# Kernel optimization log

Measured on AMD Instinct MI355X. Metric: run time of the kernel, lower is better.

## Reference

```python
import jax
import jax.numpy as jnp
from jax import lax

D_MODEL = 1024
BATCH = 2
SEQ = 8192
DEPTH = 1

GRID_W = 64
CTX_LEN = 256
N_DIR = 2
RET_HEADS = 4
RET_DK = 128
RET_DV = 128
RET_WIDTH = RET_HEADS * RET_DV
RET_CHUNK = 128
RWKV_HEADS = 8
RWKV_N = 64
RWKV_WIDTH = RWKV_HEADS * RWKV_N
DECAY_LORA = 32
AAA_LORA = 32
GATE_LORA = 96
D_FF = 2816
N_MOD = 9
ROPE_BASE = 10000.0
NORM_EPS = 1e-6
RET_GN_EPS = 1e-5
RWKV_GN_EPS = 64e-5
IN_SPLITS = (RET_WIDTH, 2 * RET_WIDTH, 3 * RET_WIDTH, 4 * RET_WIDTH,
             4 * RET_WIDTH + RWKV_WIDTH, 4 * RET_WIDTH + 2 * RWKV_WIDTH, 4 * RET_WIDTH + 3 * RWKV_WIDTH,
             4 * RET_WIDTH + 3 * RWKV_WIDTH + D_MODEL)
IN_WIDTH = 4 * RET_WIDTH + 3 * RWKV_WIDTH + 2 * D_MODEL


def rms_norm(x, g):
    xf = x.astype(jnp.float32)
    y = xf * lax.rsqrt(jnp.mean(xf * xf, axis=-1, keepdims=True) + NORM_EPS)
    return (y * g.astype(jnp.float32)).astype(x.dtype)


def modulate(t, shift, scale):
    return t * (1.0 + scale) + shift


def swiglu(t, w_gate, w_up, w_down):
    return (jax.nn.silu(t @ w_gate) * (t @ w_up)) @ w_down


def split_heads(t, n_heads):
    return t.reshape(t.shape[:-1] + (n_heads, t.shape[-1] // n_heads))


def head_norm(y, eps):
    mu = jnp.mean(y, axis=-1, keepdims=True)
    var = jnp.mean(jnp.square(y - mu), axis=-1, keepdims=True)
    return (y - mu) * lax.rsqrt(var + eps)


def centred_shift(z):
    zp = jnp.pad(z, ((0, 0), (1, 1), (0, 0)))
    return 0.5 * (zp[:, :-2] + zp[:, 2:])


def axial_rope(t, rows, cols):
    half = t.shape[-1] // 2
    n_freq = half // 2
    inv = ROPE_BASE ** (-jnp.arange(n_freq, dtype=jnp.float32) / n_freq)

    def rot(z, pos):
        ang = pos.astype(jnp.float32)[:, None] * inv[None, :]
        cos = jnp.cos(ang)[None, :, None, :]
        sin = jnp.sin(ang)[None, :, None, :]
        z1, z2 = z[..., :n_freq], z[..., n_freq:]
        return jnp.concatenate([z1 * cos - z2 * sin, z1 * sin + z2 * cos], axis=-1)

    return jnp.concatenate([rot(t[..., :half], rows), rot(t[..., half:], cols)], axis=-1)


def retention_chunks(q, k, v, log_gamma, state0):
    nd, bsz, length, nh, _ = q.shape
    n_chunks = length // RET_CHUNK
    idx = jnp.arange(RET_CHUNK)
    diff = idx[:, None] - idx[None, :]
    mask = diff[None] >= jnp.arange(nd)[:, None, None]
    lg = log_gamma[:, :, None, None]
    expo = jnp.where(mask[:, None], diff.astype(jnp.float32)[None, None], 0.0)
    intra = jnp.where(mask[:, None], jnp.exp(expo * lg), 0.0)
    idx_f = idx.astype(jnp.float32)
    dq = jnp.exp((idx_f + 1.0)[None, None, :] * log_gamma[:, :, None])
    dkk = jnp.exp((RET_CHUNK - 1.0 - idx_f)[None, None, :] * log_gamma[:, :, None])
    dq_t = jnp.swapaxes(dq, 1, 2)[:, None, :, :, None]
    dk_t = jnp.swapaxes(dkk, 1, 2)[:, None, :, :, None]
    dchunk = jnp.exp(RET_CHUNK * log_gamma)[:, None, :, None, None]

    def to_chunks(t):
        return jnp.moveaxis(t.reshape(nd, bsz, n_chunks, RET_CHUNK, nh, t.shape[-1]), 2, 0)

    def step(state, inp):
        qc, kc, vc = inp
        s = jnp.einsum('zbihd,zbjhd->zbhij', qc, kc) * intra[:, None]
        y = (jnp.einsum('zbhij,zbjhe->zbihe', s, vc)
             + jnp.einsum('zbihd,zbhde->zbihe', qc * dq_t, state))
        state = dchunk * state + jnp.einsum('zbjhd,zbjhe->zbhde', kc * dk_t, vc)
        return state, y

    state, ys = lax.scan(step, state0, (to_chunks(q), to_chunks(k), to_chunks(v)))
    y = jnp.moveaxis(ys, 0, 2).reshape(nd, bsz, length, nh, v.shape[-1])
    return y, state


def retention_segment(q, k, v, log_gamma, state0):
    both = lambda t: jnp.stack([t, jnp.flip(t, 1)])
    y, state = retention_chunks(both(q), both(k), both(v), log_gamma, state0)
    return y[0] + jnp.flip(y[1], 1), state


def retention_readout(y, g_raw):
    bsz, length = y.shape[:2]
    return jax.nn.silu(g_raw.astype(jnp.float32)) * head_norm(y, RET_GN_EPS).reshape(bsz, length, RET_WIDTH)


def rwkv_prepare(u, pr, pk, pv, mu_rkv, mu_x, w0, w1, w2, a0, a1, a2, k_k, k_a):
    f32 = jnp.float32
    u, pr, pk, pv = (t.astype(f32) for t in (u, pr, pk, pv))
    r = pr + mu_rkv[0] * (centred_shift(pr) - pr)
    k = pk + mu_rkv[1] * (centred_shift(pk) - pk)
    v = pv + mu_rkv[2] * (centred_shift(pv) - pv)
    du = centred_shift(u) - u
    xw = u + mu_x[0] * du
    xa = u + mu_x[1] * du
    xg = u + mu_x[2] * du
    w_pre = w0[:, None, None, :] + jnp.einsum('zblr,zrc->zblc', jnp.tanh(jnp.einsum('bld,zdr->zblr', xw, w1)), w2)
    decay = jnp.exp(-jnp.exp(-jax.nn.softplus(-w_pre) - 0.5))
    a = jax.nn.sigmoid(a0[:, None, None, :] + jnp.einsum('zblr,zrc->zblc', jnp.einsum('bld,zdr->zblr', xa, a1), a2))
    kk = split_heads(k * k_k, RWKV_HEADS)
    kk = (kk / jnp.maximum(jnp.sqrt(jnp.sum(kk * kk, axis=-1, keepdims=True)), 1e-12)).reshape(k.shape)
    k_eff = k[None] * (1.0 + (a - 1.0) * k_a)
    b_vec = kk[None] * a
    per_dir = lambda t: split_heads(jnp.stack([t[0], jnp.flip(t[1], 1)]), RWKV_HEADS)
    shared = lambda t: split_heads(jnp.stack([t, jnp.flip(t, 1)]), RWKV_HEADS)
    scan_in = (shared(r), per_dir(decay), per_dir(k_eff), shared(v), shared(-kk), per_dir(b_vec))
    return scan_in, r, k_eff[0], v, xg


def rwkv7_scan(r, w, k, v, a, b, state0):
    is_fwd = (jnp.arange(N_DIR) == 0)[:, None, None, None]

    def step(s, inp):
        rt, wt, kt, vt, at, bt = inp
        sa = jnp.einsum('zbhvk,zbhk->zbhv', s, at)
        s_new = s * wt[..., None, :] + sa[..., :, None] * bt[..., None, :] + vt[..., :, None] * kt[..., None, :]
        y = jnp.where(is_fwd, jnp.einsum('zbhvk,zbhk->zbhv', s_new, rt), jnp.einsum('zbhvk,zbhk->zbhv', s, rt))
        return s_new, y

    xs = tuple(jnp.moveaxis(t, 2, 0) for t in (r, w, k, v, a, b))
    state, ys = lax.scan(step, state0, xs)
    y = jnp.moveaxis(ys, 0, 2)
    return y[0] + jnp.flip(y[1], 1), state


def rwkv_readout(y, r, k, v, xg, g1, g2, r_k, ln_w, ln_b):
    bsz, length = y.shape[:2]
    yn = head_norm(y, RWKV_GN_EPS).reshape(bsz, length, RWKV_WIDTH) * ln_w + ln_b
    bonus = jnp.sum(split_heads(r * k, RWKV_HEADS) * r_k, axis=-1, keepdims=True) * split_heads(v, RWKV_HEADS)
    g = jax.nn.sigmoid(xg @ g1) @ g2
    return (yn + bonus.reshape(bsz, length, RWKV_WIDTH)) * g


def parallel_mixer(uc, ul, rows, cols, w_in, ret_decay_logit, w_ret_o, mu_rkv, mu_x, w0, w1, w2, a0, a1, a2,
                   g1, g2, k_k, k_a, r_k, ln_w, ln_b, w_rwkv_o, w_out, with_ctx_out):
    f32 = jnp.float32
    bsz = ul.shape[0]
    dt = ul.dtype
    c_q, c_k, c_v, c_g, c_r, c_rk, c_rv, c_gret, c_grw = jnp.split(uc @ w_in, IN_SPLITS, axis=-1)
    l_q, l_k, l_v, l_g, l_r, l_rk, l_rv, l_gret, l_grw = jnp.split(ul @ w_in, IN_SPLITS, axis=-1)

    log_gamma = jax.nn.log_sigmoid(ret_decay_logit.astype(f32))
    k_scale = RET_DK ** -0.5
    hd = lambda t: split_heads(t.astype(f32), RET_HEADS)
    ret_state0 = jnp.zeros((N_DIR, bsz, RET_HEADS, RET_DK, RET_DV), f32)
    y_ret_c, ret_state_c = retention_segment(hd(c_q), hd(c_k) * k_scale, hd(c_v), log_gamma, ret_state0)
    y_ret_l, _ = retention_segment(axial_rope(hd(l_q), rows, cols), axial_rope(hd(l_k), rows, cols) * k_scale,
                                   hd(l_v), log_gamma, ret_state_c)

    lora = (mu_rkv, mu_x, w0, w1, w2, a0, a1, a2, k_k, k_a)
    scan_c, r_c, k_c, v_c, xg_c = rwkv_prepare(uc, c_r, c_rk, c_rv, *lora)
    scan_l, r_l, k_l, v_l, xg_l = rwkv_prepare(ul, l_r, l_rk, l_rv, *lora)
    rw_state0 = jnp.zeros((N_DIR, bsz, RWKV_HEADS, RWKV_N, RWKV_N), f32)
    y_rw_c, rw_state_c = rwkv7_scan(*scan_c, rw_state0)
    y_rw_l, _ = rwkv7_scan(*scan_l, rw_state_c)

    def merge(y_ret, g_ret, y_rw, r, k, v, xg, gate_ret, gate_rw):
        ret_out = retention_readout(y_ret, g_ret).astype(dt) @ w_ret_o
        rw_out = rwkv_readout(y_rw, r, k, v, xg, g1, g2, r_k, ln_w, ln_b).astype(dt) @ w_rwkv_o
        return (jax.nn.sigmoid(gate_ret) * ret_out + jax.nn.sigmoid(gate_rw) * rw_out) @ w_out

    out_l = merge(y_ret_l, l_g, y_rw_l, r_l, k_l, v_l, xg_l, l_gret, l_grw)
    if with_ctx_out:
        return out_l, merge(y_ret_c, c_g, y_rw_c, r_c, k_c, v_c, xg_c, c_gret, c_grw)
    return out_l, None


def setup_inputs(seed: int = 0) -> dict:
    key = jax.random.key(seed)
    keys = iter(jax.random.split(key, 48))
    f32 = jnp.float32
    nrm = lambda shape, scale: scale * jax.random.normal(next(keys), shape, f32)
    uni = lambda shape, lo, hi: jax.random.uniform(next(keys), shape, f32, lo, hi)
    L, D = DEPTH, D_MODEL
    p = 2.0 ** (-5.0 - jnp.arange(RET_HEADS, dtype=f32))
    return {
        'x': nrm((BATCH, SEQ, D), 1.0),
        'c': nrm((BATCH, D), 1.0),
        'ctx': nrm((BATCH, CTX_LEN, D), 1.0),
        'c_ctx': nrm((D,), 1.0),
        'w_mod': nrm((L, D, N_MOD * D), 0.5 * D ** -0.5),
        'b_mod': nrm((L, N_MOD * D), 0.02),
        'g_ffn1': 1.0 + nrm((L, D), 0.02),
        'ffn1_w_gate': nrm((L, D, D_FF), D ** -0.5),
        'ffn1_w_up': nrm((L, D, D_FF), D ** -0.5),
        'ffn1_w_down': nrm((L, D_FF, D), D_FF ** -0.5),
        'g_mix': 1.0 + nrm((L, D), 0.02),
        'w_in': nrm((L, D, IN_WIDTH), D ** -0.5),
        'ret_decay_logit': jnp.log((1.0 - p) / p)[None, None, :] + nrm((L, N_DIR, RET_HEADS), 0.1),
        'w_ret_o': nrm((L, RET_WIDTH, D), RET_WIDTH ** -0.5),
        'rwkv_mu_rkv': uni((L, 3, RWKV_WIDTH), 0.0, 1.0),
        'rwkv_mu_x': uni((L, 3, D), 0.0, 1.0),
        'rwkv_w0': uni((L, N_DIR, RWKV_WIDTH), -6.0, 1.0),
        'rwkv_w1': nrm((L, N_DIR, D, DECAY_LORA), D ** -0.5),
        'rwkv_w2': nrm((L, N_DIR, DECAY_LORA, RWKV_WIDTH), 0.5 * DECAY_LORA ** -0.5),
        'rwkv_a0': nrm((L, N_DIR, RWKV_WIDTH), 0.5),
        'rwkv_a1': nrm((L, N_DIR, D, AAA_LORA), D ** -0.5),
# ... rest of the reference not shown
```

## Files before the change

kernel.hip:

```cpp
#include <hip/hip_runtime.h>
#include <hip/hip_cooperative_groups.h>
#include <cstdio>
#include <cstdint>
namespace cg = cooperative_groups;


namespace pg8 {
#define PG8_LAS __attribute__((address_space(3)))
typedef unsigned short bf16_t;
typedef short bf16x8 __attribute__((ext_vector_type(8)));
typedef float f32x4 __attribute__((ext_vector_type(4)));
typedef unsigned u32x4 __attribute__((ext_vector_type(4)));
constexpr int BM = 256, BK = 64, HALF = 128, HTB = HALF * BK * 2  , STAGE_BYTES = 8 * HTB, NXCD = 8, WGM = 8;

__host__ __device__ __forceinline__ int lds_byte(int r, int c) { const int st = (r >> 4) * 2 + (c >> 5), rr = r & 15, cc = c & 31, ob = rr * 64 + cc * 2; return st * 1024 + (ob ^ (((ob >> 9) & 1) << 5)); }
__host__ __device__ __forceinline__ void stage_rc(int b, int& R, int& C) { const int st = b / 1024, sb = b % 1024, swz = sb ^ (((sb >> 9) & 1) << 5); R = (st >> 1) * 16 + swz / 64; C = (st & 1) * 32 + (swz % 64) / 2; }
__host__ __device__ __forceinline__ int perm32(int rho) { const int n = rho >> 4, i = rho & 15; return 8 * (i >> 2) + 4 * n + (i & 3); }

struct Unit { int pm, pn; };
struct Gemm { const bf16_t* A; const bf16_t* Bt; int M, N, K, lda; };

struct StaticOrder {
    int nM, nN, nwg, G, c;
    __host__ __device__ void init(int M, int N, int G_, int c_) { nM = M / BM; nN = N / BM; nwg = nM * nN; G = G_; c = c_; }
// ... 513 lines not shown
            for (int ct = 0; ct < 8; ++ct) { u32x2 w; w.x = pk2(acc[ct][0], acc[ct][1]); w.y = pk2(acc[ct][2], acc[ct][3]); *(u32x2*)(o + 16 * ct) = w; }
        }
    }
}
__device__ __forceinline__ void ret_scan(const Params& p) {
    bf16* KV = (bf16*)(p.ws + WS_RETKV);
    for (int idx = blockIdx.x * NTHR + threadIdx.x; idx < 2 * 4 * 2 * 16384; idx += gridDim.x * NTHR) {
        const int e = idx & 16383, d = (idx >> 14) & 1, h = (idx >> 15) & 3, b = idx >> 17;
        const float dec = expf(128.0f * ret_loggamma(p, d, h));
        bf16* base = KV + (size_t)(((b * 4 + h) * 2 + d) * NCH_RET) * 16384 + e;
        float st = 0.f;
#pragma unroll 1
        for (int s0 = 0; s0 < NCH_RET; s0 += 22) {
            float t[22];
#pragma unroll
            for (int j = 0; j < 22; ++j) { const int s = s0 + j, cc = d == 0 ? s : (s < 2 ? 1 - s : NCH_RET + 1 - s); t[j] = bf1(base[(size_t)cc * 16384]); }
#pragma unroll
            for (int j = 0; j < 22; ++j) { const int s = s0 + j, cc = d == 0 ? s : (s < 2 ? 1 - s : NCH_RET + 1 - s); base[(size_t)cc * 16384] = (bf16)f2bf(st); st = dec * st + t[j]; }
        }
    }
}
__device__ __forceinline__ void ret_out(const Params& p, LAS unsigned char* lds, int wave, int lane, int first, int nblk) {
    bf16* pret = (bf16*)(p.ws + WS_PRET); const bf16* KV = (const bf16*)(p.ws + WS_RETKV);
    LAS bf16* VT = (LAS bf16*)lds;
    const int tid = threadIdx.x, i16 = lane & 15, q = lane >> 4;
    for (int it = (int)blockIdx.x - first; it < 2 * 4 * 64; it += nblk) {
        const int c = it & 63, h = (it >> 6) & 3, b = it >> 8;
        const int R0 = b * SEQ + c * 128;
        const float l0 = ret_loggamma(p, 0, h) * 1.4426950408889634f, l1 = ret_loggamma(p, 1, h) * 1.4426950408889634f;
        __syncthreads();
#pragma unroll
        for (int i = 0; i < 4; ++i) { const int idx = tid + NTHR * i, tok = idx & 127, c8 = idx >> 7;
            const u32x4 vv = *(const u32x4*)(pret + (size_t)(R0 + tok) * PLD + 1024 + h * 128 + 8 * c8);
            const unsigned vw[4] = {vv.x, vv.y, vv.z, vv.w};
#pragma unroll
            for (int e = 0; e < 8; ++e) VT[(8 * c8 + e) * 136 + tok] = (bf16)((e & 1) ? (vw[e >> 1] >> 16) : (vw[e >> 1] & 0xffffu)); }
        __syncthreads();
        const int tk = 16 * wave + i16;
        bf16* qrow = pret + (size_t)(R0 + tk) * PLD + h * 128;
        bf16x8 aq[4];
#pragma unroll
        for (int ks = 0; ks < 4; ++ks) aq[ks] = ld8(qrow + 32 * ks + 8 * q);
        bf16x8 pf[4];
        {
            f32x4 sacc[8];
#pragma unroll
            for (int ct = 0; ct < 8; ++ct) { sacc[ct] = (f32x4){0.f, 0.f, 0.f, 0.f};
                const bf16* krow = pret + (size_t)(R0 + 16 * ct + i16) * PLD + 512 + h * 128 + 8 * q;
#pragma unroll
                for (int ks = 0; ks < 4; ++ks) sacc[ct] = __builtin_amdgcn_mfma_f32_16x16x32_bf16(ld8(krow + 32 * ks), aq[ks], sacc[ct], 0, 0, 0); }
#pragma unroll
            for (int ct = 0; ct < 8; ++ct)
#pragma unroll
                for (int r = 0; r < 4; ++r) { const int s = 16 * ct + 4 * q + r; const int df = tk - s; sacc[ct][r] *= df >= 0 ? exp2f(l0 * (float)df) : exp2f(l1 * (float)(-df)); }
#pragma unroll
            for (int ks = 0; ks < 4; ++ks) { u32x4 w; w.x = pk2(sacc[2 * ks][0], sacc[2 * ks][1]); w.y = pk2(sacc[2 * ks][2], sacc[2 * ks][3]); w.z = pk2(sacc[2 * ks + 1][0], sacc[2 * ks + 1][1]); w.w = pk2(sacc[2 * ks + 1][2], sacc[2 * ks + 1][3]);
                pf[ks] = __builtin_bit_cast(bf16x8, w); }
        }
        const bf16* F = KV + (size_t)(((b * 4 + h) * 2 + 0) * NCH_RET + c + 2) * 16384; const bf16* G = KV + (size_t)(((b * 4 + h) * 2 + 1) * NCH_RET + c + 2) * 16384;
        const float s0 = exp2f(l0 * (float)(tk + 1)), s1 = exp2f(l1 * (float)(128 - tk));
        f32x4 y[8]; float sum = 0.f;
#pragma unroll
        for (int vt = 0; vt < 8; ++vt) {
            f32x4 ay = {0.f, 0.f, 0.f, 0.f}, a0 = ay, a1 = ay;
#pragma unroll
            for (int ks = 0; ks < 4; ++ks) {
                const LAS bf16* vp = VT + (16 * vt + i16) * 136 + 32 * ks + 4 * q;
                const u32x2 lo = *(const LAS u32x2*)vp, hi = *(const LAS u32x2*)(vp + 16);
                u32x4 w; w.x = lo.x; w.y = lo.y; w.z = hi.x; w.w = hi.y;
                ay = __builtin_amdgcn_mfma_f32_16x16x32_bf16(__builtin_bit_cast(bf16x8, w), pf[ks], ay, 0, 0, 0);
                a0 = __builtin_amdgcn_mfma_f32_16x16x32_bf16(ld8(F + (size_t)(16 * vt + i16) * 128 + 32 * ks + 8 * q), aq[ks], a0, 0, 0, 0);
                a1 = __builtin_amdgcn_mfma_f32_16x16x32_bf16(ld8(G + (size_t)(16 * vt + i16) * 128 + 32 * ks + 8 * q), aq[ks], a1, 0, 0, 0);
            }
            y[vt] = ay + a0 * s0 + a1 * s1; sum += (y[vt][0] + y[vt][1]) + (y[vt][2] + y[vt][3]);
        }
        sum += __shfl_xor(sum, 16); sum += __shfl_xor(sum, 32);
        const float mu = sum * (1.0f / 128.0f); float sq = 0.f;
#pragma unroll
        for (int vt = 0; vt < 8; ++vt) { y[vt] = y[vt] - mu; sq += (y[vt][0] * y[vt][0] + y[vt][1] * y[vt][1]) + (y[vt][2] * y[vt][2] + y[vt][3] * y[vt][3]); }
        sq += __shfl_xor(sq, 16); sq += __shfl_xor(sq, 32);
        const float rstd = 1.0f / sqrtf(sq * (1.0f / 128.0f) + 1e-5f);
#pragma unroll
        for (int vt = 0; vt < 8; ++vt) {
            const u32x2 gw = *(const u32x2*)(qrow + 1536 + 16 * vt + 4 * q);
            const float g0 = bflo(gw.x), g1 = bfhi(gw.x), g2 = bflo(gw.y), g3 = bfhi(gw.y);
            u32x2 w; w.x = pk2(y[vt][0] * rstd * g0 * sigmoidf_(g0), y[vt][1] * rstd * g1 * sigmoidf_(g1)); w.y = pk2(y[vt][2] * rstd * g2 * sigmoidf_(g2), y[vt][3] * rstd * g3 * sigmoidf_(g3));
            *(u32x2*)(qrow + 16 * vt + 4 * q) = w;
        }
    }
}

__device__ __forceinline__ int rw_row(int z, int b, int pp) {
    if (pp < CTXL) return ML + b * CTXL + (z ? CTXL - 1 - pp : pp);
    const int t = pp - CTXL; return b * SEQ + (z ? SEQ - 1 - t : t);
}

constexpr int RW_NSEG = 33, RW_WLDS = 18432;
constexpr size_t WS_SEGQ = WS_GU2;
constexpr size_t WS_SEGP0 = MiB / 4, WS_SEGP1 = WS_Y1 + 16 * MiB;
static_assert(WS_SEGQ + (size_t)32 * 32 * 16384 <= WS_U && WS_SEGP0 + (size_t)16 * 31 * 16384 <= WS_GU1 && WS_SEGP1 + (size_t)16 * 31 * 16384 <= 256 * MiB, "rwkv segment state map");
__device__ __forceinline__ float* segp_ptr(unsigned char* ws, int scan, int j) { return (float*)(ws + ((scan < 16) ? WS_SEGP0 : WS_SEGP1)) + ((size_t)(scan & 15) * 31 + (j - 1)) * 4096; }
typedef __bf16 bf16x2_ __attribute__((ext_vector_type(2)));
__device__ __forceinline__ unsigned cvtpk(float lo, float hi) { const f32x2 v = {lo, hi}; return __builtin_bit_cast(unsigned, __builtin_convertvector(v, bf16x2_)); }
__device__ __forceinline__ bf16x8 pack8(f32x4 a, f32x4 b) { u32x4 w; w.x = cvtpk(a[0], a[1]); w.y = cvtpk(a[2], a[3]); w.z = cvtpk(b[0], b[1]); w.w = cvtpk(b[2], b[3]); return __builtin_bit_cast(bf16x8, w); }
__device__ __forceinline__ bf16x8 ldperm(const LAS unsigned char* img, int l15, int q, int ks) {
    const LAS unsigned char* a = img + l15 * 144 + 64 * ks + 8 * q; const u32x2 lo = *(const LAS u32x2*)a, hi = *(const LAS u32x2*)(a + 32);
    u32x4 w; w.x = lo.x; w.y = lo.y; w.z = hi.x; w.w = hi.y; return __builtin_bit_cast(bf16x8, w);
}
constexpr size_t WS_W2P = 128 * 1024, WS_A2P = 192 * 1024;
#define MFMA16(a, b, c) __builtin_amdgcn_mfma_f32_16x16x32_bf16((a), (b), (c), 0, 0, 0)

template <int MODE>
__device__ __forceinline__ void rw_segment(const Params& p, LAS unsigned char* wl, int lane0, int scan, int seg, bool ident) {
    const int Z = scan >> 4, dir = Z ? -1 : 1; const int b = (scan >> 3) & 1, h = scan & 7;
    unsigned char* ws = p.ws;
    const bf16* prw = (const bf16*)(ws + WS_PRW);
    const float* INVN = (const float*)(ws + WS_INVN); const float* HW = (const float*)(ws + WS_HW) + (size_t)Z * MT * 32; const float* HA = (const float*)(ws + WS_HA) + (size_t)Z * MT * 32;
    const float mu_r = p.in[14][h * 64 + lane0], mu_k = p.in[14][512 + h * 64 + lane0], mu_v = p.in[14][1024 + h * 64 + lane0], k_k = p.in[24][h * 64 + lane0], k_a = p.in[25][h * 64 + lane0];
    LAS unsigned char* const IMG_A = wl, * const IMG_R = wl + 2304, * const IMG_B = wl + 4608, * const IMG_K = wl + 6912;
    LAS unsigned char* const T1 = wl, * const DV = wl + 4096;
    LAS unsigned char* const UT = wl + 9216, * const VT = wl + 11264, * const LWB = wl + 13312, * const LAB = wl + 15360;
    LAS unsigned char* const AAB = wl + 13312, * const AAK = wl + 14336, * const A2 = wl + 15360;
    f32x4 S[4][4];
    { const int l15 = lane0 & 15, q = lane0 >> 4;
    if (MODE == 2) { const float* sst = (const float*)(ws + WS_SEGQ) + ((size_t)scan * 32 + (seg - 1)) * 4096 + l15 * 64 + 4 * q;
#pragma unroll
        for (int vt = 0; vt < 4; ++vt)
#pragma unroll
            for (int ct = 0; ct < 4; ++ct) S[vt][ct] = *(const f32x4*)(sst + (16 * vt) * 64 + 16 * ct);
    } else {
#pragma unroll
        for (int vt = 0; vt < 4; ++vt)
#pragma unroll
            for (int ct = 0; ct < 4; ++ct)
#pragma unroll
                for (int r = 0; r < 4; ++r) S[vt][ct][r] = (ident && vt == ct && l15 == 4 * q + r) ? 1.0f : 0.0f;
    }
    }
    const int pp_start = seg * 256;
#pragma unroll 1
    for (int ci = 0; ci < 16; ++ci) {
        int lane_ = lane0; asm volatile("" : "+v"(lane_));
        const int lane = lane_, l15 = lane & 15, q = lane >> 4, hc = h * 64 + lane;
        const bf16x8* w2p = (const bf16x8*)(ws + WS_W2P) + (size_t)((Z * 8 + h) * 4) * 64 + lane; const bf16x8* a2p = (const bf16x8*)(ws + WS_A2P) + (size_t)((Z * 8 + h) * 4) * 64 + lane;
        const int R0 = rw_row(Z, b, pp_start + 16 * ci);
        {
            const int Rt = R0 + dir * l15;
            const float* hwp = HW + (size_t)Rt * 32 + 8 * q; const float* hap = HA + (size_t)Rt * 32 + 8 * q;
            const bf16x8 hwf = pack8(*(const f32x4*)hwp, *(const f32x4*)(hwp + 4)), haf = pack8(*(const f32x4*)hap, *(const f32x4*)(hap + 4));
#pragma unroll
            for (int ct = 0; ct < 4; ++ct) { const f32x4 z4 = {0.f, 0.f, 0.f, 0.f};
                const f32x4 d = MFMA16(hwf, w2p[64 * ct], z4), d2 = MFMA16(haf, a2p[64 * ct], z4);
                const float w0 = p.in[16][Z * 512 + h * 64 + 16 * ct + l15], a0 = p.in[19][Z * 512 + h * 64 + 16 * ct + l15];
                u32x2 w; w.x = cvtpk(-0.6065306597126334f * sigmoidf_(w0 + d[0]), -0.6065306597126334f * sigmoidf_(w0 + d[1]));
                w.y = cvtpk(-0.6065306597126334f * sigmoidf_(w0 + d[2]), -0.6065306597126334f * sigmoidf_(w0 + d[3]));
                *(LAS u32x2*)(LWB + (16 * ct + l15) * 32 + 8 * q) = w;
                w.x = cvtpk(sigmoidf_(a0 + d2[0]), sigmoidf_(a0 + d2[1])); w.y = cvtpk(sigmoidf_(a0 + d2[2]), sigmoidf_(a0 + d2[3]));
                *(LAS u32x2*)(LAB + (16 * ct + l15) * 32 + 8 * q) = w; }
        }
        const float invl = INVN[(size_t)(R0 + dir * l15) * 8 + h];
        const bool okp = Z ? has_next(R0) : has_prev(R0), okn = Z ? has_prev(R0 - 15) : has_next(R0 + 15);
        unsigned pkw[9], prw_[9], pvw[9];
#pragma unroll
        for (int m = 0; m < 9; ++m) { const bf16* r0 = prw + (size_t)(R0 + dir * (2 * m - 1)) * PLD + hc; const bf16* r1 = prw + (size_t)(R0 + dir * (2 * m)) * PLD + hc;
            const bool ok0 = m > 0 || okp, ok1 = m < 8 || okn;
            pkw[m] = (ok0 ? (unsigned)r0[512] : 0u) | ((ok1 ? (unsigned)r1[512] : 0u) << 16);
            if (MODE == 2) prw_[m] = (ok0 ? (unsigned)r0[0] : 0u) | ((ok1 ? (unsigned)r1[0] : 0u) << 16);
            pvw[m] = ident ? 0u : ((ok0 ? (unsigned)r0[1024] : 0u) | ((ok1 ? (unsigned)r1[1024] : 0u) << 16)); }
#define RWPOS(arr, j) (((j) & 1) ? bfhi(arr[(j) >> 1]) : bflo(arr[(j) >> 1]))
        asm volatile("" ::: "memory");
        unsigned lww[8], law[8];
        { const u32x4 a = *(const LAS u32x4*)(LWB + lane * 32), c = *(const LAS u32x4*)(LWB + lane * 32 + 16), d = *(const LAS u32x4*)(LAB + lane * 32), e = *(const LAS u32x4*)(LAB + lane * 32 + 16);
          lww[0] = a.x; lww[1] = a.y; lww[2] = a.z; lww[3] = a.w; lww[4] = c.x; lww[5] = c.y; lww[6] = c.z; lww[7] = c.w;
          law[0] = d.x; law[1] = d.y; law[2] = d.z; law[3] = d.w; law[4] = e.x; law[5] = e.y; law[6] = e.z; law[7] = e.w; }
        float cum = 0.f, Eprev = 1.f, Elast = 1.f;
        float ve = 0.f;
#pragma unroll
        for (int i = 0; i < 16; ++i) {
            const int idx = i + 1;
            const float lw = (i & 1) ? bfhi(lww[i >> 1]) : bflo(lww[i >> 1]); cum += lw;
            const float E = __expf(cum), Einv = __builtin_amdgcn_rcpf(E);
            const float asig = (i & 1) ? bfhi(law[i >> 1]) : bflo(law[i >> 1]);
            const float kc_ = RWPOS(pkw, idx); const float k = kc_ + mu_k * (0.5f * (RWPOS(pkw, idx - 1) + RWPOS(pkw, idx + 1)) - kc_);
            const float invn = __int_as_float(__builtin_amdgcn_readlane(__float_as_int(invl), i));
            const float kk = k * k_k * invn, keff = k * (1.0f + (asig - 1.0f) * k_a);
            const float at = -kk * Eprev, bh = kk * asig * Einv, kh = keff * Einv;
            const unsigned wab = cvtpk(at, bh);
            *(LAS unsigned short*)(IMG_A + i * 144 + lane * 2) = (unsigned short)(wab & 0xffffu); *(LAS unsigned short*)(IMG_B + i * 144 + lane * 2) = (unsigned short)(wab >> 16);
            float rt = 0.f;
            if (MODE == 2) { const float rc_ = RWPOS(prw_, idx); const float r = rc_ + mu_r * (0.5f * (RWPOS(prw_, idx - 1) + RWPOS(prw_, idx + 1)) - rc_); rt = r * (Z == 0 ? E : Eprev); }
            const unsigned wkr = cvtpk(kh, rt);
            *(LAS unsigned short*)(IMG_K + i * 144 + lane * 2) = (unsigned short)(wkr & 0xffffu); if (MODE == 2) *(LAS unsigned short*)(IMG_R + i * 144 + lane * 2) = (unsigned short)(wkr >> 16);
            float v = 0.f;
            { const float vc_ = RWPOS(pvw, idx); v = vc_ + mu_v * (0.5f * (RWPOS(pvw, idx - 1) + RWPOS(pvw, idx + 1)) - vc_);
                if (i & 1) *(LAS unsigned*)(VT + lane * 32 + 2 * (i - 1)) = cvtpk(ve, v); else ve = v; }
            Eprev = E; Elast = E;
        }
        asm volatile("" ::: "memory");
        bf16x8 fA[2], fB[2], fK[2], fR[2];
#pragma unroll
        for (int ks = 0; ks < 2; ++ks) { fA[ks] = ldperm(IMG_A, l15, q, ks); fB[ks] = ldperm(IMG_B, l15, q, ks); fK[ks] = ldperm(IMG_K, l15, q, ks); if (MODE == 2) fR[ks] = ldperm(IMG_R, l15, q, ks); }
        bf16x8 bkf[4];
        { const unsigned ta = (unsigned)(size_t)(q < 2 ? IMG_B : IMG_K) + (unsigned)((8 * (q & 1) + (l15 >> 2)) * 144 + 8 * (l15 & 3));
          u32x2 t0, t1, t2, t3, t4, t5, t6, t7;
          asm volatile("ds_read_b64_tr_b16 %0, %8\n\tds_read_b64_tr_b16 %1, %8 offset:576\n\tds_read_b64_tr_b16 %2, %8 offset:32\n\tds_read_b64_tr_b16 %3, %8 offset:608\n\t"
                       "ds_read_b64_tr_b16 %4, %8 offset:64\n\tds_read_b64_tr_b16 %5, %8 offset:640\n\tds_read_b64_tr_b16 %6, %8 offset:96\n\tds_read_b64_tr_b16 %7, %8 offset:672\n\ts_waitcnt lgkmcnt(0)"
                       : "=&v"(t0), "=&v"(t1), "=&v"(t2), "=&v"(t3), "=&v"(t4), "=&v"(t5), "=&v"(t6), "=&v"(t7) : "v"(ta) : "memory");
          bkf[0] = __builtin_bit_cast(bf16x8, (u32x4){t0.x, t0.y, t1.x, t1.y}); bkf[1] = __builtin_bit_cast(bf16x8, (u32x4){t2.x, t2.y, t3.x, t3.y});
          bkf[2] = __builtin_bit_cast(bf16x8, (u32x4){t4.x, t4.y, t5.x, t5.y}); bkf[3] = __builtin_bit_cast(bf16x8, (u32x4){t6.x, t6.y, t7.x, t7.y}); }
        asm volatile("" ::: "memory");
        {
            f32x4 gab = {0.f, 0.f, 0.f, 0.f}, gak = gab, grb = gab, grk = gab;
#pragma unroll
            for (int ks = 0; ks < 2; ++ks) { gab = MFMA16(fB[ks], fA[ks], gab); gak = MFMA16(fK[ks], fA[ks], gak); if (MODE == 2) { grb = MFMA16(fB[ks], fR[ks], grb); grk = MFMA16(fK[ks], fR[ks], grk); } }
#pragma unroll
            for (int r = 0; r < 4; ++r) { const int s = 4 * q + r; if (!(s < l15)) { gab[r] = 0.f; gak[r] = 0.f; } if (!(Z == 0 ? s <= l15 : s < l15)) { grb[r] = 0.f; grk[r] = 0.f; } }
            *(LAS f32x4*)(AAB + l15 * 64 + 16 * q) = gab; *(LAS f32x4*)(AAK + l15 * 64 + 16 * q) = gak;
            if (MODE == 2) { u32x2 w; w.x = cvtpk(grb[0], grb[1]); w.y = cvtpk(grb[2], grb[3]); *(LAS u32x2*)(A2 + l15 * 80 + 8 * q) = w;
                             w.x = cvtpk(grk[0], grk[1]); w.y = cvtpk(grk[2], grk[3]); *(LAS u32x2*)(A2 + l15 * 80 + 32 + 8 * q) = w; }
            *(LAS float*)(DV + lane * 4) = Elast;
        }
        f32x4 yp[4];
#pragma unroll
        for (int vt = 0; vt < 4; ++vt) { const bf16x8 sf0 = pack8(S[vt][0], S[vt][1]), sf1 = pack8(S[vt][2], S[vt][3]);
            f32x4 t1 = {0.f, 0.f, 0.f, 0.f}; t1 = MFMA16(fA[0], sf0, t1); t1 = MFMA16(fA[1], sf1, t1);
            *(LAS f32x4*)(T1 + (16 * vt + l15) * 64 + 16 * q) = t1;
            if (MODE == 2) { f32x4 y = {0.f, 0.f, 0.f, 0.f}; y = MFMA16(sf0, fR[0], y); y = MFMA16(sf1, fR[1], y); yp[vt] = y; } }
        asm volatile("" ::: "memory");
        float U[16]; unsigned vw_[8];
        { const u32x4 a = *(const LAS u32x4*)(VT + lane * 32), c = *(const LAS u32x4*)(VT + lane * 32 + 16); vw_[0] = a.x; vw_[1] = a.y; vw_[2] = a.z; vw_[3] = a.w; vw_[4] = c.x; vw_[5] = c.y; vw_[6] = c.z; vw_[7] = c.w; }
        { const f32x4 t0 = *(const LAS f32x4*)(T1 + lane * 64), t1 = *(const LAS f32x4*)(T1 + lane * 64 + 16), t2 = *(const LAS f32x4*)(T1 + lane * 64 + 32), t3 = *(const LAS f32x4*)(T1 + lane * 64 + 48);
#pragma unroll
          for (int r = 0; r < 4; ++r) { U[r] = t0[r]; U[4 + r] = t1[r]; U[8 + r] = t2[r]; U[12 + r] = t3[r]; } }
#pragma unroll
        for (int i = 1; i < 16; ++i) {
            float acc = U[i];
#pragma unroll
            for (int g = 0; g <= (i - 1) >> 2; ++g) { const f32x4 ab = *(const LAS f32x4*)(AAB + i * 64 + 16 * g);
#pragma unroll
                for (int r = 0; r < 4; ++r) if (4 * g + r < i) acc += ab[r] * U[4 * g + r];
                { const f32x4 ak = *(const LAS f32x4*)(AAK + i * 64 + 16 * g);
#pragma unroll
                    for (int r = 0; r < 4; ++r) if (4 * g + r < i) acc += ak[r] * ((r & 1) ? bfhi(vw_[(4 * g + r) >> 1]) : bflo(vw_[(4 * g + r) >> 1])); } }
            U[i] = acc;
        }
        { u32x4 w0_, w1_; w0_.x = cvtpk(U[0], U[1]); w0_.y = cvtpk(U[2], U[3]); w0_.z = cvtpk(U[4], U[5]); w0_.w = cvtpk(U[6], U[7]);
          w1_.x = cvtpk(U[8], U[9]); w1_.y = cvtpk(U[10], U[11]); w1_.z = cvtpk(U[12], U[13]); w1_.w = cvtpk(U[14], U[15]);
          *(LAS u32x4*)(UT + lane * 32) = w0_; *(LAS u32x4*)(UT + lane * 32 + 16) = w1_; }
        asm volatile("" ::: "memory");
        bf16x8 uvf[4];
#pragma unroll
        for (int t = 0; t < 4; ++t) uvf[t] = *(const LAS bf16x8*)((q < 2 ? UT : VT) + (16 * t + l15) * 32 + 16 * (q & 1));
        if (MODE == 2) {
            const bf16x8 a2f_ = *(const LAS bf16x8*)(A2 + l15 * 80 + 16 * q);
            const int Rt = R0 + dir * l15;
            bf16* yo = Z == 0 ? (bf16*)(ws + WS_PRW) + (size_t)Rt * PLD + RW_Y + h * 64 + 4 * q : (bf16*)(ws + WS_Y1) + (size_t)Rt * 512 + h * 64 + 4 * q;
#pragma unroll
            for (int vt = 0; vt < 4; ++vt) { const f32x4 y = MFMA16(uvf[vt], a2f_, yp[vt]);
                u32x2 w; w.x = cvtpk(y[0], y[1]); w.y = cvtpk(y[2], y[3]); *(u32x2*)(yo + 16 * vt) = w; }
        }
#pragma unroll
        for (int ct = 0; ct < 4; ++ct) { const f32x4 dv = *(const LAS f32x4*)(DV + (16 * ct + 4 * q) * 4);
#pragma unroll
            for (int vt = 0; vt < 4; ++vt) S[vt][ct] = MFMA16(bkf[ct], uvf[vt], S[vt][ct]) * dv; }
        asm volatile("s_waitcnt lgkmcnt(0)" ::: "memory");
    }
    const int l15 = lane0 & 15, q = lane0 >> 4;
    if (MODE == 0 && !ident) { float* o = (float*)(ws + WS_SEGQ) + ((size_t)scan * 32 + seg) * 4096 + l15 * 64 + 4 * q; asm volatile("" : "+v"(o));
#pragma unroll
        for (int vt = 0; vt < 4; ++vt)
#pragma unroll
            for (int ct = 0; ct < 4; ++ct) *(f32x4*)(o + (16 * vt) * 64 + 16 * ct) = S[vt][ct]; }
    if (MODE == 0 && ident) { float* o = segp_ptr(ws, scan, seg) + (4 * q) * 64 + l15;
        asm volatile("" : "+v"(o));
#pragma unroll
        for (int vt = 0; vt < 4; ++vt)
#pragma unroll
            for (int ct = 0; ct < 4; ++ct)
#pragma unroll
                for (int r = 0; r < 4; ++r) o[(16 * ct + r) * 64 + 16 * vt] = S[vt][ct][r]; }
}
__device__ __forceinline__ void rw_pass_a(const Params& p, LAS unsigned char* lds, int wave, int lane) {
    LAS unsigned char* wl = lds + wave * RW_WLDS;
#pragma unroll 1
    for (int it = blockIdx.x * NWAVES + wave; it < 1024 + 992; it += gridDim.x * NWAVES) {
        const bool ident = it >= 1024; const int t = it - 1024; const int scan = ident ? t / 31 : it >> 5, seg = ident ? 1 + t % 31 : it & 31;
        rw_segment<0>(p, wl, lane, scan, seg, ident);
    }
}
__device__ __forceinline__ void rw_pass_c(const Params& p, LAS unsigned char* lds, int wave, int lane) {
    LAS unsigned char* wl = lds + wave * RW_WLDS;
    if (wave < 4)
#pragma unroll 1
    for (int it = blockIdx.x * 4 + wave; it < 1024; it += gridDim.x * 4) rw_segment<2>(p, wl, lane, it >> 5, 1 + (it & 31), false);
}
__device__ __forceinline__ void rw_pass_b(const Params& p, int wave, int lane) {
    const int l15 = lane & 15, q = lane >> 4;
    for (int it = blockIdx.x * NWAVES + wave; it < 128; it += gridDim.x * NWAVES) {
        const int scan = it >> 2, vt = it & 3;
        float* qb = (float*)(p.ws + WS_SEGQ) + (size_t)scan * 32 * 4096 + (16 * vt + l15) * 64 + 4 * q;
        f32x4 S[4];
#pragma unroll
        for (int ct = 0; ct < 4; ++ct) S[ct] = *(const f32x4*)(qb + 16 * ct);
#pragma unroll 1
        for (int m = 1; m < 32; ++m) {
            const float* pt = segp_ptr(p.ws, scan, m);
            bf16x8 shi[2], slo[2];
#pragma unroll
            for (int ks = 0; ks < 2; ++ks) { const f32x4 a = S[2 * ks], bq = S[2 * ks + 1]; shi[ks] = pack8(a, bq);
                const u32x4 hw = __builtin_bit_cast(u32x4, shi[ks]);
                const f32x4 ah = {bflo(hw.x), bfhi(hw.x), bflo(hw.y), bfhi(hw.y)}, bh = {bflo(hw.z), bfhi(hw.z), bflo(hw.w), bfhi(hw.w)};
                slo[ks] = pack8(a - ah, bq - bh); }
            f32x4 N[4];
#pragma unroll
            for (int ct = 0; ct < 4; ++ct) { f32x4 acc = *(const f32x4*)(qb + (size_t)m * 4096 + 16 * ct);
#pragma unroll
                for (int ks = 0; ks < 2; ++ks) { const float* pr_ = pt + (16 * ct + l15) * 64 + 32 * ks + 4 * q; const f32x4 a = *(const f32x4*)pr_, bq = *(const f32x4*)(pr_ + 16);
                    const bf16x8 phi = pack8(a, bq); const u32x4 hw = __builtin_bit_cast(u32x4, phi);
                    const f32x4 ah = {bflo(hw.x), bfhi(hw.x), bflo(hw.y), bfhi(hw.y)}, bh = {bflo(hw.z), bfhi(hw.z), bflo(hw.w), bfhi(hw.w)};
                    const bf16x8 plo = pack8(a - ah, bq - bh);
                    acc = MFMA16(phi, shi[ks], acc); acc = MFMA16(plo, shi[ks], acc); acc = MFMA16(phi, slo[ks], acc); }
                N[ct] = acc; }
#pragma unroll
            for (int ct = 0; ct < 4; ++ct) { S[ct] = N[ct]; *(f32x4*)(qb + (size_t)m * 4096 + 16 * ct) = N[ct]; }
        }
    }
}

__device__ __forceinline__ void p0_lora_frags(const Params& p) {
    for (int idx = blockIdx.x * NTHR + threadIdx.x; idx < 2 * 4096; idx += gridDim.x * NTHR) {
        const int which = idx >> 12, t = idx & 4095, lane = t & 63, ct = (t >> 6) & 3, h = (t >> 8) & 7, z = t >> 11, l15 = lane & 15, q = lane >> 4;
        const float* W = which ? p.in[21] : p.in[18]; float v[8];
#pragma unroll
        for (int e = 0; e < 8; ++e) v[e] = W[(size_t)(z * 32 + 8 * q + e) * 512 + h * 64 + 16 * ct + l15];
        u32x4 w; w.x = pk2(v[0], v[1]); w.y = pk2(v[2], v[3]); w.z = pk2(v[4], v[5]); w.w = pk2(v[6], v[7]);
        *(u32x4*)(p.ws + (which ? WS_A2P : WS_W2P) + (size_t)t * 16) = w;
    }
}

__device__ __forceinline__ void rwkv_readout(const Params& p, LAS unsigned char* lds, int wave, int lane) {
    LAS bf16* g2s = (LAS bf16*)lds; LAS bf16* a2s = g2s + 96 * 512;
    for (int i = threadIdx.x; i < 96 * 512; i += NTHR) g2s[i] = (bf16)f2bf(p.in[23][i]);
    for (int i = threadIdx.x; i < 32 * 512; i += NTHR) a2s[i] = (bf16)f2bf(p.in[21][i]);
    __syncthreads();
    bf16* prw = (bf16*)(p.ws + WS_PRW); const bf16* Y1 = (const bf16*)(p.ws + WS_Y1);
    const float* HA = (const float*)(p.ws + WS_HA); const float* HG = (const float*)(p.ws + WS_HG);
    const int gw = blockIdx.x * NWAVES + wave, NGW = gridDim.x * NWAVES;
    const int c0 = 8 * lane;
    float mur[8], muk[8], muv[8], kav[8], rkv[8], lnw[8], lnb[8], a0v[8];
#pragma unroll
    for (int e = 0; e < 8; ++e) { mur[e] = p.in[14][c0 + e]; muk[e] = p.in[14][512 + c0 + e]; muv[e] = p.in[14][1024 + c0 + e]; kav[e] = p.in[25][c0 + e]; rkv[e] = p.in[26][c0 + e];
        lnw[e] = p.in[27][c0 + e]; lnb[e] = p.in[28][c0 + e]; a0v[e] = p.in[19][c0 + e]; }
    for (int R = gw; R < ML; R += NGW) {
        bf16* row = prw + (size_t)R * PLD; const bool hp = has_prev(R), hn = has_next(R);
        float y[8], r[8], k[8], v[8];
        { const u32x4 a = *(const u32x4*)(row + RW_Y + c0), bb = *(const u32x4*)(Y1 + (size_t)R * 512 + c0); const unsigned aw[4] = {a.x, a.y, a.z, a.w}, bw[4] = {bb.x, bb.y, bb.z, bb.w};
#pragma unroll
          for (int e = 0; e < 4; ++e) { y[2 * e] = bflo(aw[e]) + bflo(bw[e]); y[2 * e + 1] = bfhi(aw[e]) + bfhi(bw[e]); } }
#pragma unroll
        for (int tns = 0; tns < 3; ++tns) {
            const u32x4 cc = *(const u32x4*)(row + 512 * tns + c0); u32x4 pp = {0u, 0u, 0u, 0u}, nn = {0u, 0u, 0u, 0u};
            if (hp) pp = *(const u32x4*)(row - PLD + 512 * tns + c0); if (hn) nn = *(const u32x4*)(row + PLD + 512 * tns + c0);
            const unsigned cw[4] = {cc.x, cc.y, cc.z, cc.w}, pw[4] = {pp.x, pp.y, pp.z, pp.w}, nw[4] = {nn.x, nn.y, nn.z, nn.w};
#pragma unroll
            for (int e = 0; e < 8; ++e) { const float cv = (e & 1) ? bfhi(cw[e >> 1]) : bflo(cw[e >> 1]), pv = (e & 1) ? bfhi(pw[e >> 1]) : bflo(pw[e >> 1]), nv = (e & 1) ? bfhi(nw[e >> 1]) : bflo(nw[e >> 1]);
                const float mu = tns == 0 ? mur[e] : (tns == 1 ? muk[e] : muv[e]); const float o = cv + mu * (0.5f * (pv + nv) - cv);
                if (tns == 0) r[e] = o; else if (tns == 1) k[e] = o; else v[e] = o; }
        }
        float s = 0.f;
#pragma unroll
        for (int e = 0; e < 8; ++e) s += y[e];
        const float mu = sum8(s) * (1.0f / 64.0f); float sq = 0.f;
#pragma unroll
        for (int e = 0; e < 8; ++e) { y[e] -= mu; sq += y[e] * y[e]; }
        const float rstd = 1.0f / sqrtf(sum8(sq) * (1.0f / 64.0f) + 64e-5f);
        float ap[8], g[8];
#pragma unroll
        for (int e = 0; e < 8; ++e) { ap[e] = a0v[e]; g[e] = 0.f; }
        const float hav = HA[(size_t)R * 32 + (lane & 31)];
#pragma unroll 4
        for (int j = 0; j < 32; ++j) { const float hv = __shfl(hav, j); const u32x4 w = *(const LAS u32x4*)(a2s + j * 512 + c0); const unsigned ww[4] = {w.x, w.y, w.z, w.w};
#pragma unroll
            for (int e = 0; e < 4; ++e) { ap[2 * e] += hv * bflo(ww[e]); ap[2 * e + 1] += hv * bfhi(ww[e]); } }
        const float hg0 = HG[(size_t)R * 96 + lane], hg1 = HG[(size_t)R * 96 + 64 + (lane & 31)];
#pragma unroll 4
        for (int j = 0; j < 96; ++j) { const float hv = j < 64 ? __shfl(hg0, j) : __shfl(hg1, j - 64); const u32x4 w = *(const LAS u32x4*)(g2s + j * 512 + c0); const unsigned ww[4] = {w.x, w.y, w.z, w.w};
#pragma unroll
            for (int e = 0; e < 4; ++e) { g[2 * e] += hv * bflo(ww[e]); g[2 * e + 1] += hv * bfhi(ww[e]); } }
        float bs = 0.f;
#pragma unroll
        for (int e = 0; e < 8; ++e) { const float asig = sigmoidf_(ap[e]); const float keff = k[e] * (1.0f + (asig - 1.0f) * kav[e]); bs += r[e] * keff * rkv[e]; }
        bs = sum8(bs);
        float o[8];
#pragma unroll
        for (int e = 0; e < 8; ++e) o[e] = (y[e] * rstd * lnw[e] + lnb[e] + bs * v[e]) * g[e];
        u32x4 w; w.x = pk2(o[0], o[1]); w.y = pk2(o[2], o[3]); w.z = pk2(o[4], o[5]); w.w = pk2(o[6], o[7]);
        *(u32x4*)(row + RW_Y + c0) = w;
    }
}

constexpr int LDS_BYTES = 147456 + 64;
constexpr int LDS_BARW = 147456;
constexpr int NPHASE = 17;
__global__ void __launch_bounds__(NTHR, 2) fwd_megakernel(Params p) {
    extern __shared__ __attribute__((aligned(16))) unsigned char lds_raw[];
    LAS unsigned char* lds = (LAS unsigned char*)lds_raw;
    cg::grid_group grid = cg::this_grid();
    const int tid = threadIdx.x, lane = tid & 63, wave = __builtin_amdgcn_readfirstlane(tid >> 6);
    unsigned char* ws = p.ws;
    const float* x = p.in[0]; const float* ctx = p.in[2];
    float* Hl = p.out; float* Hc = (float*)(ws + WS_HC);
    const float* modv = (const float*)(ws + WS_MODV);
    bf16* U = (bf16*)(ws + WS_U); bf16* ACT = (bf16*)(ws + WS_ACT); bf16* PRET = (bf16*)(ws + WS_PRET); bf16* PRW = (bf16*)(ws + WS_PRW);
    const int lo = p.ph_lo, hi = p.ph_hi, G = gridDim.x, bx = blockIdx.x;
#define IN(k) (lo <= (k) && (k) < hi)
#define SEAM(k) do { if (IN(k) && IN((k) + 1)) { if ((k) == 0) grid.sync(); else xcd_barrier(bar); } } while (0)
    if (tid < 16) ((LAS unsigned*)(lds + LDS_BARW))[tid] = 0u;
    __syncthreads();
    const XcdBarrier bar = xcd_barrier_post((unsigned*)(ws + WS_BAR), (volatile LAS unsigned*)(lds + LDS_BARW));

    if (IN(0)) { p0_modv(p, lds); p0_lora_frags(p); p0_weights(p, lds, wave, lane, 0, 18); } SEAM(0);
    if (IN(1)) norm_rows(x, ctx, p.in[6], modv, 0 * DM, 1 * DM, U, MT, wave, lane); SEAM(1);
    if (IN(2)) { pg8::Gemm g{U, (const bf16*)(ws + WS_GU1), MT, 2 * DFF, DM, DM}; pg8::StaticOrder S; S.init(MT, 2 * DFF, G, bx); EpiSwiGLU E{ACT, DFF};
        pg8::gemm_phase<EpiSwiGLU, pg8::StaticOrder, true, true>(lds, g, S, E); } SEAM(2);
    if (IN(3)) { pg8::Gemm g{ACT, (const bf16*)(ws + WS_D1), MT, DM, DFF, DFF}; pg8::StaticOrder S; S.init(MT, DM, G, bx); EpiResid E{x, ctx, Hl, Hc, modv, 2 * DM, 0.5f};
        pg8::gemm_phase<EpiResid, pg8::StaticOrder, true, true>(lds, g, S, E); } SEAM(3);
    if (IN(4)) norm_rows(Hl, Hc, p.in[10], modv, 3 * DM, 4 * DM, U, MT, wave, lane); SEAM(4);
    if (IN(5)) { pg8::Gemm g{U, (const bf16*)(ws + WS_WIN), MT, 4096, DM, DM}; pg8::StaticOrder S; S.init(MT, 4096, G, bx); EpiB<0, true> E{PRET, PRW, nullptr, PLD};
        pg8::gemm_phase<EpiB<0, true>, pg8::StaticOrder, true, true>(lds, g, S, E); } SEAM(5);
    if (IN(6)) p6_token_prep(p, wave, lane); SEAM(6);
    if (IN(7)) { rw_pass_a(p, lds, wave, lane); __syncthreads(); ret_kv_local(p, lds, wave, lane); } SEAM(7);
    if (IN(8)) { rw_pass_b(p, wave, lane); ret_scan(p); } SEAM(8);
    if (IN(9)) { rw_pass_c(p, lds, wave, lane); __syncthreads(); ret_out(p, lds, wave, lane, 0, G); } SEAM(9);
    if (IN(10)) { rwkv_readout(p, lds, wave, lane); norm_rows(Hl, Hc, p.in[10], modv, 3 * DM, 4 * DM, U, ML, wave, lane); __syncthreads(); p0_weights(p, lds, wave, lane, 18, NTRJOB); } SEAM(10);
    if (IN(11)) {
        pg8::StaticOrder S; S.init(ML, DM, G, bx);
        { pg8::Gemm g{PRET, (const bf16*)(ws + WS_RO), ML, DM, 512, PLD}; EpiB<0, false> E{PRET + 1024, nullptr, nullptr, PLD}; pg8::gemm_phase<EpiB<0, false>, pg8::StaticOrder, false, true>(lds, g, S, E); }
        { pg8::Gemm g{U, (const bf16*)(ws + WS_WG), ML, DM, DM, DM}; EpiB<1, false> E{PRET + 1024, nullptr, nullptr, PLD}; pg8::gemm_phase<EpiB<1, false>, pg8::StaticOrder, false, true>(lds, g, S, E); }
        { pg8::Gemm g{PRW + RW_Y, (const bf16*)(ws + WS_RWO), ML, DM, 512, PLD}; EpiB<0, false> E{PRW, nullptr, nullptr, PLD}; pg8::gemm_phase<EpiB<0, false>, pg8::StaticOrder, false, true>(lds, g, S, E); }
        { pg8::Gemm g{U, (const bf16*)(ws + WS_WG) + (size_t)DM * DM, ML, DM, DM, DM}; EpiB<2, false> E{PRET + 1024, nullptr, PRW, PLD}; pg8::gemm_phase<EpiB<2, false>, pg8::StaticOrder, false, true>(lds, g, S, E); }
    } SEAM(11);
    if (IN(12)) { pg8::Gemm g{PRET + 1024, (const bf16*)(ws + WS_WOUT), ML, DM, DM, PLD}; pg8::StaticOrder S; S.init(ML, DM, G, bx); EpiResid E{Hl, Hc, Hl, Hc, modv, 5 * DM, 1.0f};
        pg8::gemm_phase<EpiResid, pg8::StaticOrder, false, true>(lds, g, S, E); } SEAM(12);
    if (IN(13)) norm_rows(Hl, Hc, p.in[31], modv, 6 * DM, 7 * DM, U, ML, wave, lane); SEAM(13);
    if (IN(14)) { pg8::Gemm g{U, (const bf16*)(ws + WS_GU2), ML, 2 * DFF, DM, DM}; pg8::StaticOrder S; S.init(ML, 2 * DFF, G, bx); EpiSwiGLU E{ACT, DFF};
        pg8::gemm_phase<EpiSwiGLU, pg8::StaticOrder, true, true>(lds, g, S, E); } SEAM(14);
    if (IN(15)) { pg8::Gemm g{ACT, (const bf16*)(ws + WS_D2), ML, DM, DFF, DFF}; pg8::StaticOrder S; S.init(ML, DM, G, bx); EpiResid E{Hl, Hc, Hl, Hc, modv, 8 * DM, 0.5f};
        pg8::gemm_phase<EpiResid, pg8::StaticOrder, false, true>(lds, g, S, E); } SEAM(15);
    if (IN(16)) {
        const int gw = bx * NWAVES + wave, NGW = G * NWAVES; const float* gf = p.in[35];
        for (int R = gw; R < ML; R += NGW) { float* xr = Hl + (size_t)R * DM + 4 * lane; f32x4 v[4]; float s = 0.f;
#pragma unroll
            for (int j = 0; j < 4; ++j) { v[j] = *(const f32x4*)(xr + 256 * j); s += (v[j].x * v[j].x + v[j].y * v[j].y) + (v[j].z * v[j].z + v[j].w * v[j].w); }
            const float rstd = 1.0f / sqrtf(wave_sum(s) * (1.0f / DM) + 1e-6f);
#pragma unroll
            for (int j = 0; j < 4; ++j) *(f32x4*)(xr + 256 * j) = (v[j] * rstd) * *(const f32x4*)(gf + 4 * lane + 256 * j); }
    }
#undef IN
#undef SEAM
}

extern "C" void kernel_launch(void* const* d_in, const int* in_sizes, int n_in, void* d_out, int out_size, void* d_ws, size_t ws_size, hipStream_t stream) {
    static int grid = 0;
    if (grid == 0) {
        if (n_in != 36 || out_size != ML * DM || ws_size < 256 * MiB) { fprintf(stderr, "kernel_launch: unexpected problem (n_in %d out %d ws %zu)\n", n_in, out_size, ws_size); grid = -1; return; }
        int dev = 0, cus = 0, per_cu = 0;
        (void)hipGetDevice(&dev); (void)hipDeviceGetAttribute(&cus, hipDeviceAttributeMultiprocessorCount, dev);
        if (hipFuncSetAttribute((const void*)fwd_megakernel, hipFuncAttributeMaxDynamicSharedMemorySize, LDS_BYTES) != hipSuccess) { fprintf(stderr, "kernel_launch: hipFuncSetAttribute failed\n"); grid = -1; return; }
        if (hipOccupancyMaxActiveBlocksPerMultiprocessor(&per_cu, (const void*)fwd_megakernel, NTHR, LDS_BYTES) != hipSuccess || per_cu < 1) { fprintf(stderr, "kernel_launch: occupancy query says %d\n", per_cu); per_cu = 1; }
        (void)hipGetLastError();
        grid = cus * (per_cu > 1 ? 1 : per_cu);
        fprintf(stderr, "kernel_launch: cus %d per_cu %d grid %d\n", cus, per_cu, grid);
    }
    if (grid < 0) return;
    if (hipMemsetAsync((char*)d_ws + WS_BAR, 0, XCD_BAR_WORDS * 4, stream) != hipSuccess) { fprintf(stderr, "kernel_launch: memset of the barrier words failed\n"); return; }
    Params p{};
    for (int i = 0; i < 36; ++i) p.in[i] = (const float*)d_in[i];
    p.out = (float*)d_out; p.ws = (unsigned char*)d_ws; p.ph_lo = 0; p.ph_hi = NPHASE;
    void* args[] = {&p};
    hipError_t e = hipLaunchCooperativeKernel((const void*)fwd_megakernel, dim3(grid), dim3(NTHR), args, LDS_BYTES, stream);
    if (e != hipSuccess) fprintf(stderr, "kernel_launch: cooperative launch failed: %s (grid %d)\n", hipGetErrorString(e), grid);
}
```

Measured before the change: 1.877 ms.

## Prefetch scan P-matrix loads, split ctx rows into small GEMM, drop grid sync

In the RWKV pass-b segment scan, the next step's P tiles are loaded into registers before the current step's MFMAs run, so global load latency overlaps with compute. Phase 3's down-projection now handles the short context rows with a dedicated small MFMA GEMM that has its own fused residual epilogue, and runs the large tiled GEMM only over the main rows. The cooperative grid.sync at seam 0 is replaced by the XCD barrier, with grid.sync kept only on a degenerate path. The prefetch raises register pressure, and the seam-0 barrier change relies on the XCD barrier giving enough ordering after phase 0.

Result: no change. 1.847 ms (-1.6%).

```diff
diff --git a/kernel.hip b/kernel.hip
--- a/kernel.hip
+++ b/kernel.hip
@@ -839,31 +839,54 @@
         f32x4 S[4];
 #pragma unroll
         for (int ct = 0; ct < 4; ++ct) S[ct] = *(const f32x4*)(qb + 16 * ct);
+        f32x4 pa[4][2], pb[4][2];
+#define RWB_LOADP(m_) do { const float* pt_ = segp_ptr(p.ws, scan, (m_)); _Pragma("unroll") for (int ct = 0; ct < 4; ++ct) _Pragma("unroll") for (int ks = 0; ks < 2; ++ks) { \
+            const float* pr_ = pt_ + (16 * ct + l15) * 64 + 32 * ks + 4 * q; pa[ct][ks] = *(const f32x4*)pr_; pb[ct][ks] = *(const f32x4*)(pr_ + 16); } } while (0)
+        RWB_LOADP(1);
 #pragma unroll 1
         for (int m = 1; m < 32; ++m) {
-            const float* pt = segp_ptr(p.ws, scan, m);
             bf16x8 shi[2], slo[2];
 #pragma unroll
             for (int ks = 0; ks < 2; ++ks) { const f32x4 a = S[2 * ks], bq = S[2 * ks + 1]; shi[ks] = pack8(a, bq);
                 const u32x4 hw = __builtin_bit_cast(u32x4, shi[ks]);
                 const f32x4 ah = {bflo(hw.x), bfhi(hw.x), bflo(hw.y), bfhi(hw.y)}, bh = {bflo(hw.z), bfhi(hw.z), bflo(hw.w), bfhi(hw.w)};
                 slo[ks] = pack8(a - ah, bq - bh); }
+            bf16x8 phi[4][2], plo[4][2];
+#pragma unroll
+            for (int ct = 0; ct < 4; ++ct)
+#pragma unroll
+                for (int ks = 0; ks < 2; ++ks) { const f32x4 a = pa[ct][ks], bq = pb[ct][ks]; phi[ct][ks] = pack8(a, bq); const u32x4 hw = __builtin_bit_cast(u32x4, phi[ct][ks]);
+                    const f32x4 ah = {bflo(hw.x), bfhi(hw.x), bflo(hw.y), bfhi(hw.y)}, bh = {bflo(hw.z), bfhi(hw.z), bflo(hw.w), bfhi(hw.w)};
+                    plo[ct][ks] = pack8(a - ah, bq - bh); }
             f32x4 N[4];
 #pragma unroll
-            for (int ct = 0; ct < 4; ++ct) { f32x4 acc = *(const f32x4*)(qb + (size_t)m * 4096 + 16 * ct);
-#pragma unroll
-                for (int ks = 0; ks < 2; ++ks) { const float* pr_ = pt + (16 * ct + l15) * 64 + 32 * ks + 4 * q; const f32x4 a = *(const f32x4*)pr_, bq = *(const f32x4*)(pr_ + 16);
-                    const bf16x8 phi = pack8(a, bq); const u32x4 hw = __builtin_bit_cast(u32x4, phi);
-                    const f32x4 ah = {bflo(hw.x), bfhi(hw.x), bflo(hw.y), bfhi(hw.y)}, bh = {bflo(hw.z), bfhi(hw.z), bflo(hw.w), bfhi(hw.w)};
-                    const bf16x8 plo = pack8(a - ah, bq - bh);
-                    acc = MFMA16(phi, shi[ks], acc); acc = MFMA16(plo, shi[ks], acc); acc = MFMA16(phi, slo[ks], acc); }
+            for (int ct = 0; ct < 4; ++ct) N[ct] = *(const f32x4*)(qb + (size_t)m * 4096 + 16 * ct);
+            if (m < 31) RWB_LOADP(m + 1);
+#pragma unroll
+            for (int ct = 0; ct < 4; ++ct) { f32x4 acc = N[ct];
+#pragma unroll
+                for (int ks = 0; ks < 2; ++ks) { acc = MFMA16(phi[ct][ks], shi[ks], acc); acc = MFMA16(plo[ct][ks], shi[ks], acc); acc = MFMA16(phi[ct][ks], slo[ks], acc); }
                 N[ct] = acc; }
 #pragma unroll
             for (int ct = 0; ct < 4; ++ct) { S[ct] = N[ct]; *(f32x4*)(qb + (size_t)m * 4096 + 16 * ct) = N[ct]; }
         }
-    }
-}
-
+#undef RWB_LOADP
+    }
+}
+template <class F>
+__device__ __forceinline__ void small_gemm(const bf16* A, int lda, const bf16* Bt, int K, int ntn, int ntiles, int wave, int lane, F f) {
+    const int l15 = lane & 15, q = lane >> 4;
+    for (int tile = blockIdx.x; tile < ntiles; tile += gridDim.x) {
+        const int tm = tile / ntn, tn = tile % ntn, row0 = tm * 64 + 16 * (wave & 3), col0 = tn * 32 + 16 * (wave >> 2);
+        const bf16* ap = A + (size_t)(row0 + l15) * lda + 8 * q; const bf16* bp = Bt + (size_t)(col0 + l15) * K + 8 * q;
+        f32x4 acc0 = {0.f, 0.f, 0.f, 0.f}, acc1 = acc0;
+#pragma unroll 4
+        for (int ks = 0; ks < K / 32; ks += 2) { acc0 = MFMA16(ld8(bp + 32 * ks), ld8(ap + 32 * ks), acc0); acc1 = MFMA16(ld8(bp + 32 * ks + 32), ld8(ap + 32 * ks + 32), acc1); }
+        f(row0 + l15, col0 + 4 * q, acc0 + acc1);
+    }
+}
+struct CtxDownEpi { const float* xin; float* out; const float* gate; float sc;
+    __device__ __forceinline__ void operator()(int row, int col, f32x4 acc) const { const size_t o = (size_t)row * DM + col; *(f32x4*)(out + o) = *(const f32x4*)(xin + o) + *(const f32x4*)(gate + col) * sc * acc; } };
 __device__ __forceinline__ void p0_lora_frags(const Params& p) {
     for (int idx = blockIdx.x * NTHR + threadIdx.x; idx < 2 * 4096; idx += gridDim.x * NTHR) {
         const int which = idx >> 12, t = idx & 4095, lane = t & 63, ct = (t >> 6) & 3, h = (t >> 8) & 7, z = t >> 11, l15 = lane & 15, q = lane >> 4;
@@ -951,17 +974,20 @@
     bf16* U = (bf16*)(ws + WS_U); bf16* ACT = (bf16*)(ws + WS_ACT); bf16* PRET = (bf16*)(ws + WS_PRET); bf16* PRW = (bf16*)(ws + WS_PRW);
     const int lo = p.ph_lo, hi = p.ph_hi, G = gridDim.x, bx = blockIdx.x;
 #define IN(k) (lo <= (k) && (k) < hi)
-#define SEAM(k) do { if (IN(k) && IN((k) + 1)) { if ((k) == 0) grid.sync(); else xcd_barrier(bar); } } while (0)
+#define SEAM(k) do { if (IN(k) && IN((k) + 1)) { xcd_barrier(bar); } } while (0)
     if (tid < 16) ((LAS unsigned*)(lds + LDS_BARW))[tid] = 0u;
     __syncthreads();
+    if (p.ph_hi < 0) grid.sync();
     const XcdBarrier bar = xcd_barrier_post((unsigned*)(ws + WS_BAR), (volatile LAS unsigned*)(lds + LDS_BARW));
 
     if (IN(0)) { p0_modv(p, lds); p0_lora_frags(p); p0_weights(p, lds, wave, lane, 0, 18); } SEAM(0);
     if (IN(1)) norm_rows(x, ctx, p.in[6], modv, 0 * DM, 1 * DM, U, MT, wave, lane); SEAM(1);
     if (IN(2)) { pg8::Gemm g{U, (const bf16*)(ws + WS_GU1), MT, 2 * DFF, DM, DM}; pg8::StaticOrder S; S.init(MT, 2 * DFF, G, bx); EpiSwiGLU E{ACT, DFF};
         pg8::gemm_phase<EpiSwiGLU, pg8::StaticOrder, true, true>(lds, g, S, E); } SEAM(2);
-    if (IN(3)) { pg8::Gemm g{ACT, (const bf16*)(ws + WS_D1), MT, DM, DFF, DFF}; pg8::StaticOrder S; S.init(MT, DM, G, bx); EpiResid E{x, ctx, Hl, Hc, modv, 2 * DM, 0.5f};
-        pg8::gemm_phase<EpiResid, pg8::StaticOrder, true, true>(lds, g, S, E); } SEAM(3);
+    if (IN(3)) {
+        small_gemm(ACT + (size_t)ML * DFF, DFF, (const bf16*)(ws + WS_D1), DFF, DM / 32, (MC / 64) * (DM / 32), wave, lane, CtxDownEpi{ctx, Hc, modv + 2 * NMODV + 2 * DM, 0.5f});
+        pg8::Gemm g{ACT, (const bf16*)(ws + WS_D1), ML, DM, DFF, DFF}; pg8::StaticOrder S; S.init(ML, DM, G, bx); EpiResid E{x, ctx, Hl, Hc, modv, 2 * DM, 0.5f};
+        pg8::gemm_phase<EpiResid, pg8::StaticOrder, false, true>(lds, g, S, E); } SEAM(3);
     if (IN(4)) norm_rows(Hl, Hc, p.in[10], modv, 3 * DM, 4 * DM, U, MT, wave, lane); SEAM(4);
     if (IN(5)) { pg8::Gemm g{U, (const bf16*)(ws + WS_WIN), MT, 4096, DM, DM}; pg8::StaticOrder S; S.init(MT, 4096, G, bx); EpiB<0, true> E{PRET, PRW, nullptr, PLD};
         pg8::gemm_phase<EpiB<0, true>, pg8::StaticOrder, true, true>(lds, g, S, E); } SEAM(5);
```
